# Optimization experiments

Measured on AMD Instinct MI355X. Metric: run time of the kernel, lower is better.

The kernel has to match this reference:

```python
"""Hybrid bidirectional encoder trunk (Hymba-style parallel head groups).

Each layer: RMSNorm -> one combined input projection whose columns are split
between a multi-head latent attention group (low-rank q / kv compression plus a
decoupled shared rotary key, DeepSeek-V3 style) and a grouped-query attention
group (per-head RMS-normalised q/k, 2-D axial rotary over a GRID_W-wide token
grid, Flux / Qwen-Image style). Both groups attend bidirectionally over all
positions, swept in 128-query blocks. Each group output is RMS-normalised, the
two are concatenated and sent through one output projection, then added to the
residual. A squared-ReLU MLP follows (pre-RMSNorm, residual add). 16 learned
meta tokens are prepended before layer 0 and dropped after the final RMSNorm.

Inputs:  x_prompt (BATCH, SEQ, D_MODEL), x_sample (DEC_BATCH, DEC_SEQ, D_MODEL)
Outputs: (y_prompt (BATCH, SEQ, D_MODEL), y_sample (DEC_BATCH, DEC_SEQ, D_MODEL))
"""
import jax, jax.numpy as jnp
from jax import lax
import numpy as np

D_MODEL = 1024
BATCH = 2
SEQ = 16384
DEPTH = 2
DEC_BATCH = 4
DEC_SEQ = 8192

N_META = 16
GRID_W = 64
Q_BLOCK = 128
ROPE_THETA = 10000.0
NORM_EPS = 1e-6

MLA_HEADS = 8
MLA_Q_LORA = 384
MLA_KV_LORA = 256
MLA_NOPE = 64
MLA_ROPE = 32
MLA_V = 64
MLA_QK = MLA_NOPE + MLA_ROPE
MLA_OUT = MLA_HEADS * MLA_V

GQA_HEADS = 8
GQA_KV_HEADS = 2
GQA_GROUP = GQA_HEADS // GQA_KV_HEADS
GQA_HEAD_DIM = 64
GQA_AXIS_DIM = GQA_HEAD_DIM // 2
GQA_OUT = GQA_HEADS * GQA_HEAD_DIM

MIX_WIDTH = MLA_OUT + GQA_OUT
D_FF = 4 * D_MODEL

IN_SIZES = (MLA_Q_LORA, MLA_KV_LORA, MLA_ROPE,
            GQA_HEADS * GQA_HEAD_DIM, GQA_KV_HEADS * GQA_HEAD_DIM, GQA_KV_HEADS * GQA_HEAD_DIM)
IN_COLS = sum(IN_SIZES)
IN_OFFSETS = tuple(int(v) for v in np.cumsum(IN_SIZES)[:-1])


def rms_norm(x, g):
    xf = x.astype(jnp.float32)
    y = xf * lax.rsqrt(jnp.mean(xf * xf, axis=-1, keepdims=True) + NORM_EPS)
    return (y * g.astype(jnp.float32)).astype(x.dtype)


def inv_freq(dim):
    return 1.0 / (ROPE_THETA ** (jnp.arange(0, dim, 2, dtype=jnp.float32) / dim))


def cos_sin(ang):
    a = jnp.concatenate([ang, ang], axis=-1)
    return jnp.cos(a), jnp.sin(a)


def apply_rope(x, cos, sin):
    half = x.shape[-1] // 2
    x1, x2 = x[..., :half], x[..., half:]
    rot = jnp.concatenate([-x2, x1], axis=-1)
    c = cos[None, :, None, :].astype(x.dtype)
    s = sin[None, :, None, :].astype(x.dtype)
    return x * c + rot * s


def apply_axial_rope(x, row_cs, col_cs):
    xr = apply_rope(x[..., :GQA_AXIS_DIM], *row_cs)
    xc = apply_rope(x[..., GQA_AXIS_DIM:], *col_cs)
    return jnp.concatenate([xr, xc], axis=-1)


def block_attention(q, k, v, scale):
    """Bidirectional softmax attention over all keys, 128-query blocks.
    q: (B, L, Hk, G, D); k: (B, L, Hk, D); v: (B, L, Hk, Dv) -> (B, L, Hk, G, Dv).
    The N_META leading meta queries form their own leading block."""
    B, L, Hk, G, D = q.shape
    n = L - N_META
    nb = n // Q_BLOCK

    def attend(qb):
        s = jnp.einsum('bqhgd,bkhd->bhgqk', qb, k).astype(jnp.float32) * scale
        p = jax.nn.softmax(s, axis=-1).astype(v.dtype)
        return jnp.einsum('bhgqk,bkhe->bqhge', p, v)

    o_meta = attend(q[:, :N_META])
    qr = q[:, N_META:].reshape(B, nb, Q_BLOCK, Hk, G, D)
    qr = jnp.moveaxis(qr, 1, 0)
    o_real = lax.map(attend, qr)
    o_real = jnp.moveaxis(o_real, 0, 1).reshape(B, n, Hk, G, v.shape[-1])
    return jnp.concatenate([o_meta, o_real], axis=1)


def encoder_layer(x, mla_cs, row_cs, col_cs, attn_norm_g, w_in, q_a_norm_g, w_q_b,
                  kv_a_norm_g, w_kv_b, gqa_q_norm_g, gqa_k_norm_g, mla_out_norm_g,
                  gqa_out_norm_g, w_out, mlp_norm_g, w_up, w_down):
    B, L, _ = x.shape
    h = rms_norm(x, attn_norm_g)
    proj = h @ w_in
    c_q, c_kv, k_rope, gq, gk, gv = jnp.split(proj, IN_OFFSETS, axis=-1)

    q = (rms_norm(c_q, q_a_norm_g) @ w_q_b).reshape(B, L, MLA_HEADS, MLA_QK)
    q_pe = apply_rope(q[..., MLA_NOPE:], *mla_cs)
    q_mla = jnp.concatenate([q[..., :MLA_NOPE], q_pe], axis=-1)[:, :, :, None, :]
    kv = (rms_norm(c_kv, kv_a_norm_g) @ w_kv_b).reshape(B, L, MLA_HEADS, MLA_NOPE + MLA_V)
    k_nope, v_mla = kv[..., :MLA_NOPE], kv[..., MLA_NOPE:]
    k_pe = apply_rope(k_rope[:, :, None, :], *mla_cs)
    k_mla = jnp.concatenate(
        [k_nope, jnp.broadcast_to(k_pe, (B, L, MLA_HEADS, MLA_ROPE))], axis=-1)
    o_mla = block_attention(q_mla, k_mla, v_mla, MLA_QK ** -0.5).reshape(B, L, MLA_OUT)

    gq = rms_norm(gq.reshape(B, L, GQA_HEADS, GQA_HEAD_DIM), gqa_q_norm_g)
    gk = rms_norm(gk.reshape(B, L, GQA_KV_HEADS, GQA_HEAD_DIM), gqa_k_norm_g)
    gv = gv.reshape(B, L, GQA_KV_HEADS, GQA_HEAD_DIM)
    gq = apply_axial_rope(gq, row_cs, col_cs).reshape(B, L, GQA_KV_HEADS, GQA_GROUP, GQA_HEAD_DIM)
    gk = apply_axial_rope(gk, row_cs, col_cs)
    o_gqa = block_attention(gq, gk, gv, GQA_HEAD_DIM ** -0.5).reshape(B, L, GQA_OUT)

    mixed = jnp.concatenate([rms_norm(o_mla, mla_out_norm_g),
                             rms_norm(o_gqa, gqa_out_norm_g)], axis=-1) @ w_out
    x = x + mixed

    u = rms_norm(x, mlp_norm_g) @ w_up
    return x + jnp.square(jax.nn.relu(u)) @ w_down


def run_trunk(x, meta_tokens, attn_norm_g, w_in, q_a_norm_g, w_q_b, kv_a_norm_g, w_kv_b,
              gqa_q_norm_g, gqa_k_norm_g, mla_out_norm_g, gqa_out_norm_g, w_out,
              mlp_norm_g, w_up, w_down, final_norm_g):
    B, n, _ = x.shape
    L = n + N_META
    meta = jnp.broadcast_to(meta_tokens.astype(x.dtype)[None], (B, N_META, D_MODEL))
    h = jnp.concatenate([meta, x], axis=1)

    pos = jnp.arange(L, dtype=jnp.float32)
    mla_cs = cos_sin(pos[:, None] * inv_freq(MLA_ROPE)[None, :])

    rows_n = n // GRID_W
    t_rows = jnp.repeat(jnp.arange(rows_n, dtype=jnp.float32), GRID_W)
    t_cols = jnp.tile(jnp.arange(GRID_W, dtype=jnp.float32), rows_n)
    zeros = jnp.zeros((N_META,), jnp.float32)
    f_ax = inv_freq(GQA_AXIS_DIM)
    row_cs = cos_sin(jnp.concatenate([zeros, t_rows])[:, None] * f_ax[None, :])
    col_cs = cos_sin(jnp.concatenate([zeros, t_cols])[:, None] * f_ax[None, :])

    for l in range(DEPTH):
        h = encoder_layer(h, mla_cs, row_cs, col_cs, attn_norm_g[l], w_in[l], q_a_norm_g[l],
                          w_q_b[l], kv_a_norm_g[l], w_kv_b[l], gqa_q_norm_g[l],
                          gqa_k_norm_g[l], mla_out_norm_g[l], gqa_out_norm_g[l], w_out[l],
                          mlp_norm_g[l], w_up[l], w_down[l])
    h = rms_norm(h, final_norm_g)
    return h[:, N_META:]


def setup_inputs(seed: int = 0) -> dict:
    key = jax.random.key(seed)
    ks = jax.random.split(key, 20)
    f32 = jnp.float32

    def w(k, shape, fan_in):
        return jax.random.normal(k, shape, f32) * (fan_in ** -0.5)

    def gain(k, shape):
        return 1.0 + 0.1 * jax.random.normal(k, shape, f32)

    return {
        "x_prompt": jax.random.normal(ks[0], (BATCH, SEQ, D_MODEL), f32),
        "x_sample": jax.random.normal(ks[1], (DEC_BATCH, DEC_SEQ, D_MODEL), f32),
        "meta_tokens": jax.random.normal(ks[2], (N_META, D_MODEL), f32),
        "attn_norm_g": gain(ks[3], (DEPTH, D_MODEL)),
        "w_in": w(ks[4], (DEPTH, D_MODEL, IN_COLS), D_MODEL),
        "q_a_norm_g": gain(ks[5], (DEPTH, MLA_Q_LORA)),
        "w_q_b": w(ks[6], (DEPTH, MLA_Q_LORA, MLA_HEADS * MLA_QK), MLA_Q_LORA),
        "kv_a_norm_g": gain(ks[7], (DEPTH, MLA_KV_LORA)),
        "w_kv_b": w(ks[8], (DEPTH, MLA_KV_LORA, MLA_HEADS * (MLA_NOPE + MLA_V)), MLA_KV_LORA),
        "gqa_q_norm_g": gain(ks[9], (DEPTH, GQA_HEAD_DIM)),
        "gqa_k_norm_g": gain(ks[10], (DEPTH, GQA_HEAD_DIM)),
        "mla_out_norm_g": gain(ks[11], (DEPTH, MLA_OUT)),
        "gqa_out_norm_g": gain(ks[12], (DEPTH, GQA_OUT)),
        "w_out": w(ks[13], (DEPTH, MIX_WIDTH, D_MODEL), MIX_WIDTH),
        "mlp_norm_g": gain(ks[14], (DEPTH, D_MODEL)),
        "w_up": w(ks[15], (DEPTH, D_MODEL, D_FF), D_MODEL),
        "w_down": w(ks[16], (DEPTH, D_FF, D_MODEL), D_FF),
        "final_norm_g": gain(ks[17], (D_MODEL,)),
    }


def reference(x_prompt, x_sample, meta_tokens, attn_norm_g, w_in, q_a_norm_g, w_q_b,
              kv_a_norm_g, w_kv_b, gqa_q_norm_g, gqa_k_norm_g, mla_out_norm_g,
              gqa_out_norm_g, w_out, mlp_norm_g, w_up, w_down, final_norm_g):
    y_prompt = run_trunk(x_prompt, meta_tokens, attn_norm_g, w_in, q_a_norm_g, w_q_b,
                         kv_a_norm_g, w_kv_b, gqa_q_norm_g, gqa_k_norm_g, mla_out_norm_g,
                         gqa_out_norm_g, w_out, mlp_norm_g, w_up, w_down, final_norm_g)
    y_sample = run_trunk(x_sample, meta_tokens, attn_norm_g, w_in, q_a_norm_g, w_q_b,
                         kv_a_norm_g, w_kv_b, gqa_q_norm_g, gqa_k_norm_g, mla_out_norm_g,
                         gqa_out_norm_g, w_out, mlp_norm_g, w_up, w_down, final_norm_g)
    return (y_prompt, y_sample)
```

## Files before the change

### kernel.hip

```cpp
#include <hip/hip_runtime.h>
#include <hip/hip_cooperative_groups.h>
#include <stdint.h>
#include <cstdio>
namespace cg = cooperative_groups;

#ifndef MK_MULTI
#define MK_MULTI 0
#endif

typedef unsigned short u16;
typedef short bf16x8 __attribute__((ext_vector_type(8)));
typedef float f32x16 __attribute__((ext_vector_type(16)));
typedef unsigned u32x4 __attribute__((ext_vector_type(4)));
typedef unsigned u32x2 __attribute__((ext_vector_type(2)));
typedef float f32x2v __attribute__((ext_vector_type(2)));
typedef __bf16 bf16x2v __attribute__((ext_vector_type(2)));
#define DI __device__ __forceinline__
#define MFMA(a, b, c) __builtin_amdgcn_mfma_f32_32x32x16_bf16((a), (b), (c), 0, 0, 0)

constexpr int MPAD = 66304;
constexpr int NTM = 518;
constexpr float EPS = 1e-6f;
constexpr float LOG2E = 1.4426950408889634f;
constexpr float QSCALE_M = 0.10206207261596575f * LOG2E;
constexpr float QSCALE_G = 0.125f * LOG2E;

constexpr size_t SZ_WIN = 1536ull * 1024, SZ_WQB = 768ull * 384, SZ_WKVB = 1024ull * 256, SZ_WOUT = 1024ull * 1024,
                 SZ_WUP = 4096ull * 1024, SZ_WDN = 1024ull * 4096;
constexpr size_t WO_IN = 0, WO_QB = WO_IN + SZ_WIN, WO_KVB = WO_QB + SZ_WQB, WO_OUT = WO_KVB + SZ_WKVB, WO_UP = WO_OUT + SZ_WOUT,
                 WO_DN = WO_UP + SZ_WUP, W_LAYER = WO_DN + SZ_WDN;
constexpr size_t OFF_W = 0;
constexpr size_t OFF_TAB = OFF_W + 2 * W_LAYER * 2;
constexpr size_t OFF_XMETA = OFF_TAB + 16400ull * 16 * 8;
constexpr size_t OFF_SSQ = OFF_XMETA + 96ull * 1024 * 4;
constexpr size_t OFF_CNT = OFF_SSQ + 4ull * MPAD * 4;
constexpr size_t OFF_HN = OFF_CNT + 1024;
constexpr size_t OFF_CQ = OFF_HN + (size_t)MPAD * 1024 * 2;
constexpr size_t OFF_CKV = OFF_CQ + (size_t)MPAD * 384 * 2;
constexpr size_t OFF_KN = OFF_CKV + (size_t)MPAD * 256 * 2;
constexpr size_t OFF_KPE = OFF_KN + (size_t)MPAD * 512 * 2;
constexpr size_t OFF_VMT = OFF_KPE + (size_t)MPAD * 32 * 2;
constexpr size_t OFF_QG = OFF_VMT + (size_t)MPAD * 512 * 2;
constexpr size_t OFF_KG = OFF_QG + (size_t)MPAD * 512 * 2;
constexpr size_t OFF_VGT = OFF_KG + (size_t)MPAD * 128 * 2;
constexpr size_t OFF_END = OFF_VGT + (size_t)MPAD * 128 * 2;
constexpr size_t OFF_U = OFF_CQ;
static_assert(OFF_U + (size_t)MPAD * 2048 * 2 <= OFF_END, "U fits");
static_assert(OFF_END <= 536870912ull, "workspace");

struct Params {
  const float* xp; const float* xs; const float* meta;
  const float* attn_g; const float* w_in; const float* qa_g; const float* w_qb; const float* kva_g; const float* w_kvb;
  const float* gq_g; const float* gk_g; const float* mo_g; const float* go_g; const float* w_out; const float* mlp_g;
  const float* w_up; const float* w_dn; const float* fin_g;
  float* out; char* ws;
  int phase_lo, phase_hi;
};

DI unsigned pack2(float a, float b) { f32x2v f = {a, b}; bf16x2v v = __builtin_convertvector(f, bf16x2v); return __builtin_bit_cast(unsigned, v); }
DI u16 f2bf(float a) { return (u16)(pack2(a, 0.f) & 0xffffu); }
DI void store4(u16* dst, float a, float b, float c, float d) { u32x2 v = {pack2(a, b), pack2(c, d)}; *(u32x2*)dst = v; }
DI int crow(int i, int h) { return (i & 3) + 8 * (i >> 2) + 4 * h; }
DI int swap23(int r) { return (r & 0x13) | ((r & 4) << 1) | ((r & 8) >> 1); }
DI float xhalf(float v) { return __shfl_xor(v, 32); }

DI void decode_tile(int T, int& seq, int& i) {
  if (T < 258) { seq = (T >= 129) ? 1 : 0; i = T - seq * 129; }
  else { int u = T - 258; int q = u / 65; seq = 2 + q; i = u - q * 65; }
}
DI int seq_base(int seq) { return seq < 2 ? seq * 16512 : 33024 + (seq - 2) * 8320; }

DI const float* xrow_src(const Params& p, int g, bool from_input) {
  int T = g >> 7, r = g & 127, seq, i; decode_tile(T, seq, i);
  if (i == 0) {
    if (r < 112) return nullptr;
    return from_input ? p.meta + (size_t)(r - 112) * 1024 : (const float*)(p.ws + OFF_XMETA) + (size_t)(seq * 16 + r - 112) * 1024;
  }
  int j = (i - 1) * 128 + r;
  if (seq < 2) { size_t row = (size_t)seq * 16384 + j; return from_input ? p.xp + row * 1024 : p.out + row * 1024; }
  size_t row = (size_t)(seq - 2) * 8192 + j;
  return from_input ? p.xs + row * 1024 : p.out + (32768 + row) * 1024;
}
DI float* xrow_dst(const Params& p, int g) {
  int T = g >> 7, r = g & 127, seq, i; decode_tile(T, seq, i);
  if (i == 0) {
    if (r < 112) return nullptr;
    return (float*)(p.ws + OFF_XMETA) + (size_t)(seq * 16 + r - 112) * 1024;
  }
  int j = (i - 1) * 128 + r;
  if (seq < 2) { size_t row = (size_t)seq * 16384 + j; return p.out + row * 1024; }
  size_t row = (size_t)(seq - 2) * 8192 + j;
  return p.out + (32768 + row) * 1024;
}

DI int mapcol(int kind, int n) {
  if (kind == 1) { if (n < 640) return n; if (n < 1408) return n + 32; if (n < 1440) return 640 + (n - 1408); return -1; }
  if (kind == 2) { if (n < 512) return (n >> 6) * 96 + (n & 63); int m = n - 512; return (m >> 5) * 96 + 64 + (m & 31); }
  if (kind == 3) { if (n < 512) return (n >> 6) * 128 + (n & 63); int m = n - 512; return (m >> 6) * 128 + 64 + (m & 63); }
  return n;
}
DI void prep_weight(const float* __restrict__ src, int Nsrc, u16* __restrict__ dst, int Nout, int K, const float* gA, const float* gB,
                    int ksplit, int kind, int gtid, int gthreads) {
  const int total = Nout * (K >> 3);
  for (int u = gtid; u < total; u += gthreads) {
    const int n = u % Nout, kc = u / Nout;
    const int col = mapcol(kind, n);
    const int k = kc * 8;
    float v[8];
#pragma unroll
    for (int j = 0; j < 8; ++j) {
      float x = 0.f;
      if (col >= 0) {
        x = src[(size_t)(k + j) * Nsrc + col];
        if (gA) x *= (k + j < ksplit) ? gA[k + j] : gB[k + j - ksplit];
      }
      v[j] = x;
    }
    u32x4 o = {pack2(v[0], v[1]), pack2(v[2], v[3]), pack2(v[4], v[5]), pack2(v[6], v[7])};
    *(u32x4*)(dst + (size_t)n * K + k) = o;
  }
}

DI void phase_prep(const Params& p, int tid) {
  const int gtid = blockIdx.x * 256 + tid, gthreads = gridDim.x * 256;
  u16* W = (u16*)(p.ws + OFF_W);
  for (int l = 0; l < 2; ++l) {
    u16* Wl = W + (size_t)l * W_LAYER;
    prep_weight(p.w_in + (size_t)l * 1024 * 1440, 1440, Wl + WO_IN, 1536, 1024, nullptr, nullptr, 0, 1, gtid, gthreads);
    prep_weight(p.w_qb + (size_t)l * 384 * 768, 768, Wl + WO_QB, 768, 384, p.qa_g + l * 384, p.qa_g + l * 384, 384, 2, gtid, gthreads);
    prep_weight(p.w_kvb + (size_t)l * 256 * 1024, 1024, Wl + WO_KVB, 1024, 256, p.kva_g + l * 256, p.kva_g + l * 256, 256, 3, gtid, gthreads);
    prep_weight(p.w_out + (size_t)l * 1024 * 1024, 1024, Wl + WO_OUT, 1024, 1024, p.mo_g + l * 512, p.go_g + l * 512, 512, 0, gtid, gthreads);
    prep_weight(p.w_up + (size_t)l * 1024 * 4096, 4096, Wl + WO_UP, 4096, 1024, nullptr, nullptr, 0, 0, gtid, gthreads);
    prep_weight(p.w_dn + (size_t)l * 4096 * 1024, 1024, Wl + WO_DN, 1024, 4096, nullptr, nullptr, 0, 0, gtid, gthreads);
  }
  float2* tab = (float2*)(p.ws + OFF_TAB);
  for (int u = gtid; u < 16400 * 16; u += gthreads) {
    const int pos = u >> 4, f = u & 15;
    const float invf = 1.0f / powf(10000.0f, (float)(2 * f) / 32.0f);
    const float ang = (float)pos * invf;
    const double rev = (double)ang * 0.15915494309189535;
    const double fr = rev - rint(rev);
    const float x = (float)(2.0 * fr);
    tab[u] = make_float2(cospif(x), sinpif(x));
  }
  float* xm = (float*)(p.ws + OFF_XMETA);
  for (int u = gtid; u < 96 * 1024; u += gthreads) xm[u] = p.meta[u & 16383];
  int* cnt = (int*)(p.ws + OFF_CNT);
  if (gtid < 64) cnt[gtid] = 0;
}

DI void phase_norm(const Params& p, const float* __restrict__ gain, bool from_input, bool zero_ssq, int tid) {
  const int lane = tid & 63;
  const int gw = blockIdx.x * 4 + (tid >> 6), nw = gridDim.x * 4;
  u16* HN = (u16*)(p.ws + OFF_HN);
  float* ssq = (float*)(p.ws + OFF_SSQ);
  for (int g = gw; g < MPAD; g += nw) {
    const float* xr = xrow_src(p, g, from_input);
    u16* hr = HN + (size_t)g * 1024;
    if (!xr) {
      u32x4 z = {0u, 0u, 0u, 0u};
      *(u32x4*)(hr + lane * 16) = z;
      *(u32x4*)(hr + lane * 16 + 8) = z;
    } else {
      float4 v[4];
#pragma unroll
      for (int q = 0; q < 4; ++q) v[q] = ((const float4*)xr)[lane + 64 * q];
      float ss = 0.f;
#pragma unroll
      for (int q = 0; q < 4; ++q) ss += v[q].x * v[q].x + v[q].y * v[q].y + v[q].z * v[q].z + v[q].w * v[q].w;
#pragma unroll
      for (int o = 32; o >= 1; o >>= 1) ss += __shfl_xor(ss, o);
      const float rstd = rsqrtf(ss * (1.0f / 1024.0f) + EPS);
#pragma unroll
      for (int q = 0; q < 4; ++q) {
        const float4 gg = ((const float4*)gain)[lane + 64 * q];
        store4(hr + 4 * (lane + 64 * q), v[q].x * rstd * gg.x, v[q].y * rstd * gg.y, v[q].z * rstd * gg.z, v[q].w * rstd * gg.w);
      }
    }
    if (zero_ssq && lane < 4) ssq[(size_t)lane * MPAD + g] = 0.f;
  }
}

DI void phase_final(const Params& p, int tid) {
  const int lane = tid & 63;
  const int gw = blockIdx.x * 4 + (tid >> 6), nw = gridDim.x * 4;
  for (int g = gw; g < MPAD; g += nw) {
    if (((g >> 7) == 0) || ((g >> 7) == 129) || ((g >> 7) >= 258 && ((g >> 7) - 258) % 65 == 0)) continue;
    float* xr = xrow_dst(p, g);
    float4 v[4];
#pragma unroll
    for (int q = 0; q < 4; ++q) v[q] = ((const float4*)xr)[lane + 64 * q];
    float ss = 0.f;
#pragma unroll
    for (int q = 0; q < 4; ++q) ss += v[q].x * v[q].x + v[q].y * v[q].y + v[q].z * v[q].z + v[q].w * v[q].w;
#pragma unroll
    for (int o = 32; o >= 1; o >>= 1) ss += __shfl_xor(ss, o);
    const float rstd = rsqrtf(ss * (1.0f / 1024.0f) + EPS);
#pragma unroll
    for (int q = 0; q < 4; ++q) {
      const float4 gg = ((const float4*)p.fin_g)[lane + 64 * q];
      float4 o = make_float4(v[q].x * rstd * gg.x, v[q].y * rstd * gg.y, v[q].z * rstd * gg.z, v[q].w * rstd * gg.w);
      ((float4*)xr)[lane + 64 * q] = o;
    }
  }
}

constexpr int GP = 72;
struct APLin { const u16* A; int lda; DI const u16* ptr(int row, int k0) const { return A + (size_t)row * lda + k0; } };
struct APMix { const u16* QM; const u16* QG;
  DI const u16* ptr(int row, int k0) const { return k0 < 512 ? QM + (size_t)row * 768 + (k0 >> 6) * 96 : QG + (size_t)row * 512 + (k0 - 512); } };

template <bool MIDK, class AP, class EPI>
DI void gemm_tile(const AP& ap, const u16* __restrict__ W, int ldw, int K, int m0, int n0, const EPI& epi, char* smem, float r0, float r1, int tid) {
  u16* sA = (u16*)smem;
  u16* sB = sA + 128 * GP;
  const int lane = tid & 63, wave = tid >> 6, r = lane & 31, h = lane >> 5, wm = wave >> 1, wn = wave & 1;
  const int lrow = tid >> 3, lkc = (tid & 7) * 8;
  u32x4 ra[4], rb[4];
  f32x16 acc[2][2];
#pragma unroll
  for (int a = 0; a < 2; ++a)
#pragma unroll
    for (int b = 0; b < 2; ++b)
#pragma unroll
      for (int i = 0; i < 16; ++i) acc[a][b][i] = 0.f;
  const int nk = K >> 6;
#pragma unroll
  for (int q = 0; q < 4; ++q) {
    ra[q] = *(const u32x4*)(ap.ptr(m0 + lrow + 32 * q, 0) + lkc);
    rb[q] = *(const u32x4*)(W + (size_t)(n0 + lrow + 32 * q) * ldw + lkc);
  }
  for (int kt = 0; kt < nk; ++kt) {
    __syncthreads();
#pragma unroll
    for (int q = 0; q < 4; ++q) {
      *(u32x4*)(sA + (lrow + 32 * q) * GP + lkc) = ra[q];
      *(u32x4*)(sB + (lrow + 32 * q) * GP + lkc) = rb[q];
    }
    __syncthreads();
    if (kt + 1 < nk) {
      const int k0 = (kt + 1) << 6;
#pragma unroll
      for (int q = 0; q < 4; ++q) {
        ra[q] = *(const u32x4*)(ap.ptr(m0 + lrow + 32 * q, k0) + lkc);
        rb[q] = *(const u32x4*)(W + (size_t)(n0 + lrow + 32 * q) * ldw + k0 + lkc);
      }
    }
#pragma unroll
    for (int ks = 0; ks < 4; ++ks) {
      bf16x8 wf[2], xf[2];
#pragma unroll
      for (int a = 0; a < 2; ++a) {
        wf[a] = *(const bf16x8*)(sB + (wn * 64 + a * 32 + r) * GP + ks * 16 + h * 8);
        xf[a] = *(const bf16x8*)(sA + (wm * 64 + a * 32 + r) * GP + ks * 16 + h * 8);
      }
#pragma unroll
      for (int a = 0; a < 2; ++a)
#pragma unroll
        for (int b = 0; b < 2; ++b) acc[a][b] = MFMA(wf[a], xf[b], acc[a][b]);
    }
    if (MIDK && kt == 7) {
#pragma unroll
      for (int a = 0; a < 2; ++a)
#pragma unroll
        for (int i = 0; i < 16; ++i) { acc[a][0][i] *= r0; acc[a][1][i] *= r1; }
    }
  }
  epi(acc, n0 + wn * 64, m0 + wm * 64, r, h);
}

DI void rope16(float (&v)[16], const float2* __restrict__ tabrow, int h) {
#pragma unroll
  for (int i = 0; i < 8; ++i) {
    const int f = (i & 3) + 8 * (i >> 2) + 4 * h;
    const float2 cs = tabrow[f];
    const float x1 = v[i], x2 = v[i + 8];
    v[i] = x1 * cs.x - x2 * cs.y;
    v[i + 8] = x2 * cs.x + x1 * cs.y;
  }
}

struct EpiIn {
  u16 *CQ, *CKV, *QG, *KG, *VGT, *KPE; float *ssq_q, *ssq_kv; const float *gq_g, *gk_g; const float2* tab;
  DI void operator()(f32x16 (&acc)[2][2], int nb, int mb, int r, int h) const {
    int seq, it; decode_tile(mb >> 7, seq, it);
#pragma unroll
    for (int ti = 0; ti < 2; ++ti) {
      const int g = mb + ti * 32 + r, rr = g & 127;
      if (nb < 640) {
        u16* dst = nb < 384 ? CQ + (size_t)g * 384 + nb : CKV + (size_t)g * 256 + (nb - 384);
        float ss = 0.f;
#pragma unroll
        for (int fi = 0; fi < 2; ++fi)
#pragma unroll
          for (int g4 = 0; g4 < 4; ++g4) {
            const float a0 = acc[fi][ti][4 * g4], a1 = acc[fi][ti][4 * g4 + 1], a2 = acc[fi][ti][4 * g4 + 2], a3 = acc[fi][ti][4 * g4 + 3];
            ss += a0 * a0 + a1 * a1 + a2 * a2 + a3 * a3;
            store4(dst + fi * 32 + 8 * g4 + 4 * h, a0, a1, a2, a3);
          }
        ss += xhalf(ss);
        if (h == 0) unsafeAtomicAdd((nb < 384 ? ssq_q : ssq_kv) + g, ss);
      } else if (nb < 1280) {
        const bool isq = nb < 1152;
        const float* gg = isq ? gq_g : gk_g;
        float ss = 0.f;
#pragma unroll
        for (int fi = 0; fi < 2; ++fi)
#pragma unroll
          for (int i = 0; i < 16; ++i) ss += acc[fi][ti][i] * acc[fi][ti][i];
        ss += xhalf(ss);
        const float rstd = rsqrtf(ss * (1.0f / 64.0f) + EPS);
        const float osc = isq ? QSCALE_G : 1.0f;
        int prow = 0, pcol = 0;
        if (it > 0) { const int j = (it - 1) * 128 + rr; prow = j >> 6; pcol = j & 63; }
        u16* dst = isq ? QG + (size_t)g * 512 + (nb - 640) : KG + (size_t)g * 128 + (nb - 1152);
#pragma unroll
        for (int fi = 0; fi < 2; ++fi) {
          const int pos = fi == 0 ? prow : pcol;
          float v[16];
#pragma unroll
          for (int i = 0; i < 16; ++i) v[i] = acc[fi][ti][i] * rstd * gg[fi * 32 + crow(i, h)];
          rope16(v, tab + pos * 16, h);
#pragma unroll
          for (int g4 = 0; g4 < 4; ++g4)
            store4(dst + fi * 32 + 8 * g4 + 4 * h, v[4 * g4] * osc, v[4 * g4 + 1] * osc, v[4 * g4 + 2] * osc, v[4 * g4 + 3] * osc);
        }
      } else if (nb < 1408) {
#pragma unroll
        for (int fi = 0; fi < 2; ++fi)
#pragma unroll
          for (int i = 0; i < 16; ++i) VGT[(size_t)(nb - 1280 + fi * 32 + crow(i, h)) * MPAD + g] = f2bf(acc[fi][ti][i]);
      } else if (nb == 1408) {
        int pos = 128 * it + rr - 112; pos = pos < 0 ? 0 : pos;
        float v[16];
#pragma unroll
        for (int i = 0; i < 16; ++i) v[i] = acc[0][ti][i];
        rope16(v, tab + pos * 16, h);
#pragma unroll
        for (int g4 = 0; g4 < 4; ++g4) store4(KPE + (size_t)g * 32 + 8 * g4 + 4 * h, v[4 * g4], v[4 * g4 + 1], v[4 * g4 + 2], v[4 * g4 + 3]);
      }
    }
  }
};

struct EpiQB {
  u16* QM; const float* ssq_q; const float2* tab;
  DI void operator()(f32x16 (&acc)[2][2], int nb, int mb, int r, int h) const {
    int seq, it; decode_tile(mb >> 7, seq, it);
#pragma unroll
    for (int ti = 0; ti < 2; ++ti) {
      const int g = mb + ti * 32 + r, rr = g & 127;
      const float sc = rsqrtf(ssq_q[g] * (1.0f / 384.0f) + EPS) * QSCALE_M;
      if (nb < 512) {
        u16* dst = QM + (size_t)g * 768 + (nb >> 6) * 96;
#pragma unroll
        for (int fi = 0; fi < 2; ++fi)
#pragma unroll
          for (int g4 = 0; g4 < 4; ++g4)
            store4(dst + fi * 32 + 8 * g4 + 4 * h, acc[fi][ti][4 * g4] * sc, acc[fi][ti][4 * g4 + 1] * sc, acc[fi][ti][4 * g4 + 2] * sc, acc[fi][ti][4 * g4 + 3] * sc);
      } else {
        int pos = 128 * it + rr - 112; pos = pos < 0 ? 0 : pos;
#pragma unroll
        for (int fi = 0; fi < 2; ++fi) {
          const int head = ((nb - 512) >> 5) + fi;
          float v[16];
#pragma unroll
          for (int i = 0; i < 16; ++i) v[i] = acc[fi][ti][i] * sc;
          rope16(v, tab + pos * 16, h);
          u16* dst = QM + (size_t)g * 768 + head * 96 + 64;
#pragma unroll
          for (int g4 = 0; g4 < 4; ++g4) store4(dst + 8 * g4 + 4 * h, v[4 * g4], v[4 * g4 + 1], v[4 * g4 + 2], v[4 * g4 + 3]);
        }
      }
    }
  }
};

struct EpiKVB {
  u16 *KN, *VMT; const float* ssq_kv;
  DI void operator()(f32x16 (&acc)[2][2], int nb, int mb, int r, int h) const {
#pragma unroll
    for (int ti = 0; ti < 2; ++ti) {
      const int g = mb + ti * 32 + r;
      const float sc = rsqrtf(ssq_kv[g] * (1.0f / 256.0f) + EPS);
      if (nb < 512) {
        u16* dst = KN + (size_t)g * 512 + nb;
#pragma unroll
        for (int fi = 0; fi < 2; ++fi)
#pragma unroll
          for (int g4 = 0; g4 < 4; ++g4)
            store4(dst + fi * 32 + 8 * g4 + 4 * h, acc[fi][ti][4 * g4] * sc, acc[fi][ti][4 * g4 + 1] * sc, acc[fi][ti][4 * g4 + 2] * sc, acc[fi][ti][4 * g4 + 3] * sc);
      } else {
#pragma unroll
        for (int fi = 0; fi < 2; ++fi)
#pragma unroll
          for (int i = 0; i < 16; ++i) VMT[(size_t)(nb - 512 + fi * 32 + crow(i, h)) * MPAD + g] = f2bf(acc[fi][ti][i] * sc);
      }
    }
  }
};

struct EpiRes {
  const Params* p; bool from_input; float fin0, fin1;
  DI void operator()(f32x16 (&acc)[2][2], int nb, int mb, int r, int h) const {
#pragma unroll
    for (int ti = 0; ti < 2; ++ti) {
      const int g = mb + ti * 32 + r;
      const float sc = ti == 0 ? fin0 : fin1;
      const float* xs = xrow_src(*p, g, from_input);
      float* xd = xrow_dst(*p, g);
      if (xd) {
#pragma unroll
        for (int fi = 0; fi < 2; ++fi)
#pragma unroll
          for (int g4 = 0; g4 < 4; ++g4) {
            const int c = nb + fi * 32 + 8 * g4 + 4 * h;
            float4 x = *(const float4*)(xs + c);
            x.x += acc[fi][ti][4 * g4] * sc; x.y += acc[fi][ti][4 * g4 + 1] * sc; x.z += acc[fi][ti][4 * g4 + 2] * sc; x.w += acc[fi][ti][4 * g4 + 3] * sc;
            *(float4*)(xd + c) = x;
          }
      }
    }
  }
};

struct EpiUp {
  u16* U; int ncol0;
  DI void operator()(f32x16 (&acc)[2][2], int nb, int mb, int r, int h) const {
#pragma unroll
    for (int ti = 0; ti < 2; ++ti) {
      const int g = mb + ti * 32 + r;
      u16* dst = U + (size_t)g * 2048 + (nb - ncol0);
#pragma unroll
      for (int fi = 0; fi < 2; ++fi)
#pragma unroll
        for (int g4 = 0; g4 < 4; ++g4) {
          float a0 = fmaxf(acc[fi][ti][4 * g4], 0.f), a1 = fmaxf(acc[fi][ti][4 * g4 + 1], 0.f), a2 = fmaxf(acc[fi][ti][4 * g4 + 2], 0.f), a3 = fmaxf(acc[fi][ti][4 * g4 + 3], 0.f);
          store4(dst + fi * 32 + 8 * g4 + 4 * h, a0 * a0, a1 * a1, a2 * a2, a3 * a3);
        }
    }
  }
};

template <int DQK>
DI void attn_item(const u16* __restrict__ Qb, int qpitch, const u16* __restrict__ Kb, int kpitch, const u16* __restrict__ KPEb,
                  const u16* __restrict__ Vt, float* __restrict__ ssq, int rowq0, int rowk0, int nt, char* smem, int tid) {
  constexpr int KP = DQK + 8, NKS = DQK / 16, KCH = DQK / 8, NKL = 64 * KCH / 256;
  u16* sK = (u16*)smem;
  u16* sV = sK + 64 * KP;
  const int lane = tid & 63, wave = tid >> 6, r = lane & 31, h = lane >> 5;
  bf16x8 qf[NKS];
  const int myrow = rowq0 + wave * 32 + r;
  {
    const u16* qrow = Qb + (size_t)myrow * qpitch + h * 8;
#pragma unroll
    for (int ks = 0; ks < NKS; ++ks) qf[ks] = *(const bf16x8*)(qrow + ks * 16);
  }
  f32x16 o[2];
#pragma unroll
  for (int a = 0; a < 2; ++a)
#pragma unroll
    for (int i = 0; i < 16; ++i) o[a][i] = 0.f;
  float m = -1e30f, l = 0.f;
  u32x4 rk[NKL], rv[2];
  const int sr = swap23(r);
#pragma unroll
  for (int q = 0; q < NKL; ++q) {
    const int c = tid + 256 * q, row = c / KCH, cc = c % KCH;
    const u16* src = (DQK == 96 && cc >= 8) ? KPEb + (size_t)(rowk0 + row) * 32 + (cc - 8) * 8 : Kb + (size_t)(rowk0 + row) * kpitch + cc * 8;
    rk[q] = *(const u32x4*)src;
  }
#pragma unroll
  for (int q = 0; q < 2; ++q) {
    const int c = tid + 256 * q, dv = c >> 3, kc = c & 7;
    rv[q] = *(const u32x4*)(Vt + (size_t)dv * MPAD + rowk0 + kc * 8);
  }
  for (int t = 0; t < nt; ++t) {
    __syncthreads();
#pragma unroll
    for (int q = 0; q < NKL; ++q) {
      const int c = tid + 256 * q, row = c / KCH, cc = c % KCH;
      *(u32x4*)(sK + row * KP + cc * 8) = rk[q];
    }
#pragma unroll
    for (int q = 0; q < 2; ++q) {
      const int c = tid + 256 * q, dv = c >> 3, kc = c & 7;
      *(u32x4*)(sV + dv * GP + kc * 8) = rv[q];
    }
    __syncthreads();
    if (t + 1 < nt) {
      const int row0 = rowk0 + (t + 1) * 64;
#pragma unroll
      for (int q = 0; q < NKL; ++q) {
        const int c = tid + 256 * q, row = c / KCH, cc = c % KCH;
        const u16* src = (DQK == 96 && cc >= 8) ? KPEb + (size_t)(row0 + row) * 32 + (cc - 8) * 8 : Kb + (size_t)(row0 + row) * kpitch + cc * 8;
        rk[q] = *(const u32x4*)src;
      }
#pragma unroll
      for (int q = 0; q < 2; ++q) {
        const int c = tid + 256 * q, dv = c >> 3, kc = c & 7;
        rv[q] = *(const u32x4*)(Vt + (size_t)dv * MPAD + row0 + kc * 8);
      }
    }
    f32x16 s[2];
#pragma unroll
    for (int kb = 0; kb < 2; ++kb) {
#pragma unroll
      for (int i = 0; i < 16; ++i) s[kb][i] = 0.f;
#pragma unroll
      for (int ks = 0; ks < NKS; ++ks) {
        const bf16x8 a = *(const bf16x8*)(sK + (kb * 32 + sr) * KP + ks * 16 + h * 8);
        s[kb] = MFMA(a, qf[ks], s[kb]);
      }
    }
    if (t == 0) {
#pragma unroll
      for (int i = 0; i < 16; ++i) {
        s[0][i] = -1e30f;
        if (swap23(crow(i, h)) < 16) s[1][i] = -1e30f;
      }
    }
    float mx = s[0][0];
#pragma unroll
    for (int kb = 0; kb < 2; ++kb)
#pragma unroll
      for (int i = 0; i < 16; ++i) mx = fmaxf(mx, s[kb][i]);
    mx = fmaxf(mx, xhalf(mx));
    const float mn = fmaxf(m, mx);
    const float alpha = __builtin_amdgcn_exp2f(m - mn);
    m = mn;
    float psum = 0.f;
#pragma unroll
    for (int kb = 0; kb < 2; ++kb)
#pragma unroll
      for (int i = 0; i < 16; ++i) { const float pv = __builtin_amdgcn_exp2f(s[kb][i] - mn); s[kb][i] = pv; psum += pv; }
    l = l * alpha + psum;
#pragma unroll
    for (int a = 0; a < 2; ++a)
#pragma unroll
      for (int i = 0; i < 16; ++i) o[a][i] *= alpha;
#pragma unroll
    for (int kb = 0; kb < 2; ++kb)
#pragma unroll
      for (int s2 = 0; s2 < 2; ++s2) {
        u32x4 pk = {pack2(s[kb][8 * s2], s[kb][8 * s2 + 1]), pack2(s[kb][8 * s2 + 2], s[kb][8 * s2 + 3]),
                    pack2(s[kb][8 * s2 + 4], s[kb][8 * s2 + 5]), pack2(s[kb][8 * s2 + 6], s[kb][8 * s2 + 7])};
        const bf16x8 pf = __builtin_bit_cast(bf16x8, pk);
#pragma unroll
        for (int db = 0; db < 2; ++db) {
          const bf16x8 a = *(const bf16x8*)(sV + (db * 32 + r) * GP + kb * 32 + s2 * 16 + h * 8);
          o[db] = MFMA(a, pf, o[db]);
        }
      }
  }
  l += xhalf(l);
  const float inv = 1.0f / l;
  float ss = 0.f;
  u16* orow = (u16*)Qb + (size_t)myrow * qpitch;
#pragma unroll
  for (int db = 0; db < 2; ++db)
#pragma unroll
    for (int g4 = 0; g4 < 4; ++g4) {
      const float a0 = o[db][4 * g4] * inv, a1 = o[db][4 * g4 + 1] * inv, a2 = o[db][4 * g4 + 2] * inv, a3 = o[db][4 * g4 + 3] * inv;
      ss += a0 * a0 + a1 * a1 + a2 * a2 + a3 * a3;
      store4(orow + db * 32 + 8 * g4 + 4 * h, a0, a1, a2, a3);
    }
  ss += xhalf(ss);
  if (h == 0) unsafeAtomicAdd(ssq + myrow, ss);
}

constexpr int N_ITEMS = 8288;
DI void phase_attn(const Params& p, int layer, char* smem, int* s_item, int tid) {
  int* cnt = (int*)(p.ws + OFF_CNT) + layer;
  u16* QM = (u16*)(p.ws + OFF_HN);
  const u16* KN = (const u16*)(p.ws + OFF_KN);
  const u16* KPE = (const u16*)(p.ws + OFF_KPE);
  const u16* VMT = (const u16*)(p.ws + OFF_VMT);
  u16* QG = (u16*)(p.ws + OFF_QG);
  const u16* KG = (const u16*)(p.ws + OFF_KG);
  const u16* VGT = (const u16*)(p.ws + OFF_VGT);
  float* ssq = (float*)(p.ws + OFF_SSQ);
  for (;;) {
    if (tid == 0) *s_item = atomicAdd(cnt, 1);
    __syncthreads();
    const int it = *s_item;
    __syncthreads();
    if (it >= N_ITEMS) break;
    int grp, seq, head, qi, nt;
    if (it < 4128) { grp = it / 2064; const int u = it - grp * 2064; const int sh = u / 129; qi = u - sh * 129; seq = sh >> 3; head = sh & 7; nt = 257; }
    else { const int u0 = it - 4128; grp = u0 / 2080; const int u = u0 - grp * 2080; const int sh = u / 65; qi = u - sh * 65; seq = 2 + (sh >> 3); head = sh & 7; nt = 129; }
    const int P = seq_base(seq);
    if (grp == 0)
      attn_item<96>(QM + head * 96, 768, KN + head * 64, 512, KPE, VMT + (size_t)head * 64 * MPAD, ssq + 2 * (size_t)MPAD, P + qi * 128, P + 64, nt, smem, tid);
    else
      attn_item<64>(QG + head * 64, 512, KG + (head >> 2) * 64, 128, nullptr, VGT + (size_t)(head >> 2) * 64 * MPAD, ssq + 3 * (size_t)MPAD, P + qi * 128, P + 64, nt, smem, tid);
  }
}

__global__ void __launch_bounds__(256, 2) mega(Params pin) {
  __shared__ __attribute__((aligned(16))) char smem[2 * 128 * GP * 2];
  __shared__ int s_item;
  const int G = gridDim.x, b = blockIdx.x;
  const int vb = ((G & 7) == 0) ? ((b & 7) * (G >> 3) + (b >> 3)) : b;
  for (int ph = pin.phase_lo; ph < pin.phase_hi; ++ph) {
    if (ph > pin.phase_lo) cg::this_grid().sync();
    Params p = pin;
    asm volatile("" : "+s"(p.xp), "+s"(p.xs), "+s"(p.meta), "+s"(p.attn_g), "+s"(p.w_in), "+s"(p.qa_g), "+s"(p.w_qb), "+s"(p.kva_g), "+s"(p.w_kvb), "+s"(p.gq_g));
    asm volatile("" : "+s"(p.gk_g), "+s"(p.mo_g), "+s"(p.go_g), "+s"(p.w_out), "+s"(p.mlp_g), "+s"(p.w_up), "+s"(p.w_dn), "+s"(p.fin_g), "+s"(p.out), "+s"(p.ws));
    int tid = threadIdx.x;
    asm volatile("" : "+v"(tid));
    const int lane = tid & 63, wave = tid >> 6, r = lane & 31;
    float* ssq = (float*)(p.ws + OFF_SSQ);
    const float2* tab = (const float2*)(p.ws + OFF_TAB);
    if (ph == 0) { phase_prep(p, tid); continue; }
    if (ph == 21) { phase_final(p, tid); continue; }
    const int layer = (ph - 1) / 10, sub = (ph - 1) % 10;
    const u16* Wl = (const u16*)(p.ws + OFF_W) + (size_t)layer * W_LAYER;
    if (sub == 0) {
      phase_norm(p, p.attn_g + layer * 1024, layer == 0, true, tid);
    } else if (sub == 1) {
      EpiIn e; e.CQ = (u16*)(p.ws + OFF_CQ); e.CKV = (u16*)(p.ws + OFF_CKV); e.QG = (u16*)(p.ws + OFF_QG); e.KG = (u16*)(p.ws + OFF_KG);
      e.VGT = (u16*)(p.ws + OFF_VGT); e.KPE = (u16*)(p.ws + OFF_KPE); e.ssq_q = ssq; e.ssq_kv = ssq + MPAD;
      e.gq_g = p.gq_g + layer * 64; e.gk_g = p.gk_g + layer * 64; e.tab = tab;
      APLin ap{(const u16*)(p.ws + OFF_HN), 1024};
      for (int t = vb; t < NTM * 12; t += G) { const int mt = t / 12, nt = t - mt * 12; gemm_tile<false>(ap, Wl + WO_IN, 1024, 1024, mt * 128, nt * 128, e, smem, 1.f, 1.f, tid); }
    } else if (sub == 2) {
      EpiQB e2; e2.QM = (u16*)(p.ws + OFF_HN); e2.ssq_q = ssq; e2.tab = tab;
      EpiKVB e3; e3.KN = (u16*)(p.ws + OFF_KN); e3.VMT = (u16*)(p.ws + OFF_VMT); e3.ssq_kv = ssq + MPAD;
      APLin a2{(const u16*)(p.ws + OFF_CQ), 384};
      APLin a3{(const u16*)(p.ws + OFF_CKV), 256};
      for (int t = vb; t < NTM * 14; t += G) {
        if (t < NTM * 6) { const int mt = t / 6, nt = t - mt * 6; gemm_tile<false>(a2, Wl + WO_QB, 384, 384, mt * 128, nt * 128, e2, smem, 1.f, 1.f, tid); }
        else { const int u = t - NTM * 6; const int mt = u >> 3, nt = u & 7; gemm_tile<false>(a3, Wl + WO_KVB, 256, 256, mt * 128, nt * 128, e3, smem, 1.f, 1.f, tid); }
      }
    } else if (sub == 3) {
      phase_attn(p, layer, smem, &s_item, tid);
    } else if (sub == 4) {
      APMix ap{(const u16*)(p.ws + OFF_HN), (const u16*)(p.ws + OFF_QG)};
      for (int t = vb; t < NTM * 8; t += G) {
        const int mt = t >> 3, nt = t & 7;
        const int g0 = mt * 128 + (wave >> 1) * 64 + r;
        const float ra0 = rsqrtf(ssq[2 * (size_t)MPAD + g0] * (1.0f / 512.0f) + EPS), rg0 = rsqrtf(ssq[3 * (size_t)MPAD + g0] * (1.0f / 512.0f) + EPS);
        const float ra1 = rsqrtf(ssq[2 * (size_t)MPAD + g0 + 32] * (1.0f / 512.0f) + EPS), rg1 = rsqrtf(ssq[3 * (size_t)MPAD + g0 + 32] * (1.0f / 512.0f) + EPS);
        EpiRes e; e.p = &p; e.from_input = (layer == 0); e.fin0 = rg0; e.fin1 = rg1;
        gemm_tile<true>(ap, Wl + WO_OUT, 1024, 1024, mt * 128, nt * 128, e, smem, ra0 / rg0, ra1 / rg1, tid);
      }
    } else if (sub == 5) {
      phase_norm(p, p.mlp_g + layer * 1024, false, false, tid);
    } else if (sub == 6 || sub == 8) {
      const int half = (sub - 6) >> 1;
      EpiUp e; e.U = (u16*)(p.ws + OFF_U); e.ncol0 = half * 2048;
      APLin ap{(const u16*)(p.ws + OFF_HN), 1024};
      for (int t = vb; t < NTM * 16; t += G) { const int mt = t >> 4, nt = t & 15; gemm_tile<false>(ap, Wl + WO_UP, 1024, 1024, mt * 128, half * 2048 + nt * 128, e, smem, 1.f, 1.f, tid); }
    } else {
      const int half = (sub - 7) >> 1;
      EpiRes e; e.p = &p; e.from_input = false; e.fin0 = 1.f; e.fin1 = 1.f;
      APLin ap{(const u16*)(p.ws + OFF_U), 2048};
      for (int t = vb; t < NTM * 8; t += G) { const int mt = t >> 3, nt = t & 7; gemm_tile<false>(ap, Wl + WO_DN + half * 2048, 4096, 2048, mt * 128, nt * 128, e, smem, 1.f, 1.f, tid); }
    }
  }
}

extern "C" void kernel_launch(void* const* d_in, const int* in_sizes, int n_in, void* d_out, int out_size, void* d_ws, size_t ws_size,
                              hipStream_t stream) {
  static int grid_blocks = 0;
  if (!grid_blocks) {
    int dev = 0, cus = 0, per_cu = 0;
    hipGetDevice(&dev);
    hipDeviceGetAttribute(&cus, hipDeviceAttributeMultiprocessorCount, dev);
    hipOccupancyMaxActiveBlocksPerMultiprocessor(&per_cu, mega, 256, 0);
    if (per_cu > 2) per_cu = 2;
    if (per_cu < 1) per_cu = 1;
    grid_blocks = cus * per_cu;
  }
  Params p{};
  p.xp = (const float*)d_in[0]; p.xs = (const float*)d_in[1]; p.meta = (const float*)d_in[2];
  p.attn_g = (const float*)d_in[3]; p.w_in = (const float*)d_in[4]; p.qa_g = (const float*)d_in[5]; p.w_qb = (const float*)d_in[6];
  p.kva_g = (const float*)d_in[7]; p.w_kvb = (const float*)d_in[8]; p.gq_g = (const float*)d_in[9]; p.gk_g = (const float*)d_in[10];
  p.mo_g = (const float*)d_in[11]; p.go_g = (const float*)d_in[12]; p.w_out = (const float*)d_in[13]; p.mlp_g = (const float*)d_in[14];
  p.w_up = (const float*)d_in[15]; p.w_dn = (const float*)d_in[16]; p.fin_g = (const float*)d_in[17];
  p.out = (float*)d_out; p.ws = (char*)d_ws;
#if MK_MULTI
  for (int ph = 0; ph < 22; ++ph) {
    p.phase_lo = ph; p.phase_hi = ph + 1;
    hipLaunchKernelGGL(mega, dim3(grid_blocks), dim3(256), 0, stream, p);
  }
#else
  p.phase_lo = 0; p.phase_hi = 22;
  void* args[] = {&p};
  hipError_t e = hipLaunchCooperativeKernel((void*)mega, dim3(grid_blocks), dim3(256), args, 0, stream);
  if (e != hipSuccess) fprintf(stderr, "cooperative launch failed: %s (grid %d)\n", hipGetErrorString(e), grid_blocks);
#endif
}
```

Measured before the change: 17.58 ms.

## Stage GEMM epilogues through LDS, double-buffer attention, restructure MLP split, add probe steps

GEMM epilogues now write the accumulator tile into LDS per wave and then emit coalesced 16-byte row stores for CQ/CKV/QM/KN/U and the residual updates. The attention loop is rebuilt around a context struct with double-buffered K/V in LDS, prefetching two tiles ahead, and a lazy max-rescale that only rescales when the running max grows past a threshold. The MLP is split by row halves with full 4096-wide U instead of column halves, so the down projection runs with K=4096 in one pass. It also adds optional dry-run probe phases under PROBE_MASK (off by default) that re-run a phase without its epilogue for timing. Tradeoffs are larger LDS use, an extra __syncthreads per tile, and more complicated control flow.

```diff
diff --git a/kernel.hip b/kernel.hip
--- a/kernel.hip
+++ b/kernel.hip
@@ -4,6 +4,9 @@
 #include <cstdio>
 namespace cg = cooperative_groups;
 
+#ifndef PROBE_MASK
+#define PROBE_MASK 0
+#endif
 #ifndef MK_MULTI
 #define MK_MULTI 0
 #endif
@@ -16,6 +19,7 @@
 typedef float f32x2v __attribute__((ext_vector_type(2)));
 typedef __bf16 bf16x2v __attribute__((ext_vector_type(2)));
 #define DI __device__ __forceinline__
+#define WAVE_LDS_FENCE() asm volatile("s_waitcnt lgkmcnt(0)" ::: "memory")
 #define MFMA(a, b, c) __builtin_amdgcn_mfma_f32_32x32x16_bf16((a), (b), (c), 0, 0, 0)
 
 constexpr int MPAD = 66304;
@@ -45,7 +49,7 @@
 constexpr size_t OFF_VGT = OFF_KG + (size_t)MPAD * 128 * 2;
 constexpr size_t OFF_END = OFF_VGT + (size_t)MPAD * 128 * 2;
 constexpr size_t OFF_U = OFF_CQ;
-static_assert(OFF_U + (size_t)MPAD * 2048 * 2 <= OFF_END, "U fits");
+static_assert(OFF_U + (size_t)259 * 128 * 4096 * 2 <= OFF_END, "U fits");
 static_assert(OFF_END <= 536870912ull, "workspace");
 
 struct Params {
@@ -54,7 +58,7 @@
   const float* gq_g; const float* gk_g; const float* mo_g; const float* go_g; const float* w_out; const float* mlp_g;
   const float* w_up; const float* w_dn; const float* fin_g;
   float* out; char* ws;
-  int phase_lo, phase_hi;
+  int phase_lo, phase_hi, probe, pad_;
 };
 
 DI unsigned pack2(float a, float b) { f32x2v f = {a, b}; bf16x2v v = __builtin_convertvector(f, bf16x2v); return __builtin_bit_cast(unsigned, v); }
@@ -211,7 +215,7 @@
   DI const u16* ptr(int row, int k0) const { return k0 < 512 ? QM + (size_t)row * 768 + (k0 >> 6) * 96 : QG + (size_t)row * 512 + (k0 - 512); } };
 
 template <bool MIDK, class AP, class EPI>
-DI void gemm_tile(const AP& ap, const u16* __restrict__ W, int ldw, int K, int m0, int n0, const EPI& epi, char* smem, float r0, float r1, int tid) {
+DI void gemm_tile(const AP& ap, const u16* __restrict__ W, int ldw, int K, int m0, int n0, const EPI& epi, char* smem, float r0, float r1, int tid, bool dry) {
   u16* sA = (u16*)smem;
   u16* sB = sA + 128 * GP;
   const int lane = tid & 63, wave = tid >> 6, r = lane & 31, h = lane >> 5, wm = wave >> 1, wn = wave & 1;
@@ -266,7 +270,31 @@
         for (int i = 0; i < 16; ++i) { acc[a][0][i] *= r0; acc[a][1][i] *= r1; }
     }
   }
-  epi(acc, n0 + wn * 64, m0 + wm * 64, r, h);
+  __syncthreads();
+  if (!dry) epi(acc, n0 + wn * 64, m0 + wm * 64, lane, (u16*)smem + wave * 64 * GP);
+}
+
+struct ColId { DI int operator()(int ch) const { return ch * 8; } };
+struct ColRope { DI int operator()(int ch) const { return (ch >> 2) * 96 + (ch & 3) * 8; } };
+
+template <class COLF>
+DI void stage_store(f32x16 (&acc)[2][2], u16* wl, int lane, u16* dst0, size_t pitch, const COLF& colf) {
+  const int r = lane & 31, h = lane >> 5;
+#pragma unroll
+  for (int rb = 0; rb < 2; ++rb)
+#pragma unroll
+    for (int lb = 0; lb < 2; ++lb)
+#pragma unroll
+      for (int g4 = 0; g4 < 4; ++g4)
+        store4(wl + (lb * 32 + r) * GP + rb * 32 + 8 * g4 + 4 * h, acc[rb][lb][4 * g4], acc[rb][lb][4 * g4 + 1], acc[rb][lb][4 * g4 + 2], acc[rb][lb][4 * g4 + 3]);
+  WAVE_LDS_FENCE();
+#pragma unroll
+  for (int it = 0; it < 8; ++it) {
+    const int row = it * 8 + (lane >> 3), ch = lane & 7;
+    const u32x4 v = *(const u32x4*)(wl + row * GP + ch * 8);
+    *(u32x4*)(dst0 + (size_t)row * pitch + colf(ch)) = v;
+  }
+  WAVE_LDS_FENCE();
 }
 
 DI void rope16(float (&v)[16], const float2* __restrict__ tabrow, int h) {
@@ -282,22 +310,18 @@
 
 struct EpiIn {
   u16 *CQ, *CKV, *QG, *KG, *VGT, *KPE; float *ssq_q, *ssq_kv; const float *gq_g, *gk_g; const float2* tab;
-  DI void operator()(f32x16 (&acc)[2][2], int nb, int mb, int r, int h) const {
+  DI void operator()(f32x16 (&acc)[2][2], int nb, int mb, int lane, u16* wl) const {
+    const int r = lane & 31, h = lane >> 5;
     int seq, it; decode_tile(mb >> 7, seq, it);
 #pragma unroll
     for (int ti = 0; ti < 2; ++ti) {
       const int g = mb + ti * 32 + r, rr = g & 127;
       if (nb < 640) {
-        u16* dst = nb < 384 ? CQ + (size_t)g * 384 + nb : CKV + (size_t)g * 256 + (nb - 384);
         float ss = 0.f;
 #pragma unroll
         for (int fi = 0; fi < 2; ++fi)
 #pragma unroll
-          for (int g4 = 0; g4 < 4; ++g4) {
-            const float a0 = acc[fi][ti][4 * g4], a1 = acc[fi][ti][4 * g4 + 1], a2 = acc[fi][ti][4 * g4 + 2], a3 = acc[fi][ti][4 * g4 + 3];
-            ss += a0 * a0 + a1 * a1 + a2 * a2 + a3 * a3;
-            store4(dst + fi * 32 + 8 * g4 + 4 * h, a0, a1, a2, a3);
-          }
+          for (int i = 0; i < 16; ++i) ss += acc[fi][ti][i] * acc[fi][ti][i];
         ss += xhalf(ss);
         if (h == 0) unsafeAtomicAdd((nb < 384 ? ssq_q : ssq_kv) + g, ss);
       } else if (nb < 1280) {
@@ -340,56 +364,56 @@
         for (int g4 = 0; g4 < 4; ++g4) store4(KPE + (size_t)g * 32 + 8 * g4 + 4 * h, v[4 * g4], v[4 * g4 + 1], v[4 * g4 + 2], v[4 * g4 + 3]);
       }
     }
+    if (nb < 384) stage_store(acc, wl, lane, CQ + (size_t)mb * 384 + nb, 384, ColId());
+    else if (nb < 640) stage_store(acc, wl, lane, CKV + (size_t)mb * 256 + (nb - 384), 256, ColId());
   }
 };
 
 struct EpiQB {
   u16* QM; const float* ssq_q; const float2* tab;
-  DI void operator()(f32x16 (&acc)[2][2], int nb, int mb, int r, int h) const {
+  DI void operator()(f32x16 (&acc)[2][2], int nb, int mb, int lane, u16* wl) const {
+    const int r = lane & 31, h = lane >> 5;
     int seq, it; decode_tile(mb >> 7, seq, it);
 #pragma unroll
     for (int ti = 0; ti < 2; ++ti) {
       const int g = mb + ti * 32 + r, rr = g & 127;
       const float sc = rsqrtf(ssq_q[g] * (1.0f / 384.0f) + EPS) * QSCALE_M;
       if (nb < 512) {
-        u16* dst = QM + (size_t)g * 768 + (nb >> 6) * 96;
 #pragma unroll
         for (int fi = 0; fi < 2; ++fi)
 #pragma unroll
-          for (int g4 = 0; g4 < 4; ++g4)
-            store4(dst + fi * 32 + 8 * g4 + 4 * h, acc[fi][ti][4 * g4] * sc, acc[fi][ti][4 * g4 + 1] * sc, acc[fi][ti][4 * g4 + 2] * sc, acc[fi][ti][4 * g4 + 3] * sc);
+          for (int i = 0; i < 16; ++i) acc[fi][ti][i] *= sc;
       } else {
         int pos = 128 * it + rr - 112; pos = pos < 0 ? 0 : pos;
 #pragma unroll
         for (int fi = 0; fi < 2; ++fi) {
-          const int head = ((nb - 512) >> 5) + fi;
           float v[16];
 #pragma unroll
           for (int i = 0; i < 16; ++i) v[i] = acc[fi][ti][i] * sc;
           rope16(v, tab + pos * 16, h);
-          u16* dst = QM + (size_t)g * 768 + head * 96 + 64;
-#pragma unroll
-          for (int g4 = 0; g4 < 4; ++g4) store4(dst + 8 * g4 + 4 * h, v[4 * g4], v[4 * g4 + 1], v[4 * g4 + 2], v[4 * g4 + 3]);
+#pragma unroll
+          for (int i = 0; i < 16; ++i) acc[fi][ti][i] = v[i];
         }
       }
     }
+    if (nb < 512) stage_store(acc, wl, lane, QM + (size_t)mb * 768 + (nb >> 6) * 96, 768, ColId());
+    else stage_store(acc, wl, lane, QM + (size_t)mb * 768 + ((nb - 512) >> 5) * 96 + 64, 768, ColRope());
   }
 };
 
 struct EpiKVB {
   u16 *KN, *VMT; const float* ssq_kv;
-  DI void operator()(f32x16 (&acc)[2][2], int nb, int mb, int r, int h) const {
+  DI void operator()(f32x16 (&acc)[2][2], int nb, int mb, int lane, u16* wl) const {
+    const int r = lane & 31, h = lane >> 5;
 #pragma unroll
     for (int ti = 0; ti < 2; ++ti) {
       const int g = mb + ti * 32 + r;
       const float sc = rsqrtf(ssq_kv[g] * (1.0f / 256.0f) + EPS);
       if (nb < 512) {
-        u16* dst = KN + (size_t)g * 512 + nb;
 #pragma unroll
         for (int fi = 0; fi < 2; ++fi)
 #pragma unroll
-          for (int g4 = 0; g4 < 4; ++g4)
-            store4(dst + fi * 32 + 8 * g4 + 4 * h, acc[fi][ti][4 * g4] * sc, acc[fi][ti][4 * g4 + 1] * sc, acc[fi][ti][4 * g4 + 2] * sc, acc[fi][ti][4 * g4 + 3] * sc);
+          for (int i = 0; i < 16; ++i) acc[fi][ti][i] *= sc;
       } else {
 #pragma unroll
         for (int fi = 0; fi < 2; ++fi)
@@ -397,162 +421,220 @@
           for (int i = 0; i < 16; ++i) VMT[(size_t)(nb - 512 + fi * 32 + crow(i, h)) * MPAD + g] = f2bf(acc[fi][ti][i] * sc);
       }
     }
+    if (nb < 512) stage_store(acc, wl, lane, KN + (size_t)mb * 512 + nb, 512, ColId());
   }
 };
 
+DI void res_bases(const Params& p, int mt, bool from_input, const float*& sb, float*& db, int& minrow) {
+  int seq, it; decode_tile(mt, seq, it);
+  float* xm = (float*)(p.ws + OFF_XMETA);
+  if (it == 0) {
+    minrow = 112;
+    db = xm + ((ptrdiff_t)seq * 16 - 112) * 1024;
+    sb = from_input ? p.meta - 112 * 1024 : db;
+  } else {
+    minrow = 0;
+    const size_t row = seq < 2 ? (size_t)seq * 16384 + (size_t)(it - 1) * 128 : 32768 + (size_t)(seq - 2) * 8192 + (size_t)(it - 1) * 128;
+    db = p.out + row * 1024;
+    sb = from_input ? (seq < 2 ? p.xp + row * 1024 : p.xs + (row - 32768) * 1024) : db;
+  }
+}
+
 struct EpiRes {
-  const Params* p; bool from_input; float fin0, fin1;
-  DI void operator()(f32x16 (&acc)[2][2], int nb, int mb, int r, int h) const {
-#pragma unroll
-    for (int ti = 0; ti < 2; ++ti) {
-      const int g = mb + ti * 32 + r;
-      const float sc = ti == 0 ? fin0 : fin1;
-      const float* xs = xrow_src(*p, g, from_input);
-      float* xd = xrow_dst(*p, g);
-      if (xd) {
-#pragma unroll
-        for (int fi = 0; fi < 2; ++fi)
-#pragma unroll
-          for (int g4 = 0; g4 < 4; ++g4) {
-            const int c = nb + fi * 32 + 8 * g4 + 4 * h;
-            float4 x = *(const float4*)(xs + c);
-            x.x += acc[fi][ti][4 * g4] * sc; x.y += acc[fi][ti][4 * g4 + 1] * sc; x.z += acc[fi][ti][4 * g4 + 2] * sc; x.w += acc[fi][ti][4 * g4 + 3] * sc;
-            *(float4*)(xd + c) = x;
-          }
-      }
+  const float* sb; float* db; int minrow; float fin0, fin1;
+  DI void operator()(f32x16 (&acc)[2][2], int nb, int mb, int lane, u16* wl) const {
+    const int r = lane & 31, h = lane >> 5, mbl = mb & 127;
+    float* wf = (float*)wl;
+#pragma unroll
+    for (int fi = 0; fi < 2; ++fi) {
+#pragma unroll
+      for (int ti = 0; ti < 2; ++ti) {
+        const float sc = ti == 0 ? fin0 : fin1;
+#pragma unroll
+        for (int g4 = 0; g4 < 4; ++g4) {
+          float4 o = make_float4(acc[fi][ti][4 * g4] * sc, acc[fi][ti][4 * g4 + 1] * sc, acc[fi][ti][4 * g4 + 2] * sc, acc[fi][ti][4 * g4 + 3] * sc);
+          *(float4*)(wf + (ti * 32 + r) * 36 + 8 * g4 + 4 * h) = o;
+        }
+      }
+      WAVE_LDS_FENCE();
+#pragma unroll
+      for (int it = 0; it < 8; ++it) {
+        const int row = it * 8 + (lane >> 3), ch = lane & 7;
+        const float4 a = *(const float4*)(wf + row * 36 + ch * 4);
+        const int trow = mbl + row;
+        if (trow >= minrow) {
+          const size_t off = (size_t)trow * 1024 + nb + fi * 32 + ch * 4;
+          float4 x = *(const float4*)(sb + off);
+          x.x += a.x; x.y += a.y; x.z += a.z; x.w += a.w;
+          *(float4*)(db + off) = x;
+        }
+      }
+      WAVE_LDS_FENCE();
     }
   }
 };
 
 struct EpiUp {
-  u16* U; int ncol0;
-  DI void operator()(f32x16 (&acc)[2][2], int nb, int mb, int r, int h) const {
-#pragma unroll
-    for (int ti = 0; ti < 2; ++ti) {
-      const int g = mb + ti * 32 + r;
-      u16* dst = U + (size_t)g * 2048 + (nb - ncol0);
+  u16* U0;
+  DI void operator()(f32x16 (&acc)[2][2], int nb, int mb, int lane, u16* wl) const {
+#pragma unroll
+    for (int ti = 0; ti < 2; ++ti)
 #pragma unroll
       for (int fi = 0; fi < 2; ++fi)
 #pragma unroll
-        for (int g4 = 0; g4 < 4; ++g4) {
-          float a0 = fmaxf(acc[fi][ti][4 * g4], 0.f), a1 = fmaxf(acc[fi][ti][4 * g4 + 1], 0.f), a2 = fmaxf(acc[fi][ti][4 * g4 + 2], 0.f), a3 = fmaxf(acc[fi][ti][4 * g4 + 3], 0.f);
-          store4(dst + fi * 32 + 8 * g4 + 4 * h, a0 * a0, a1 * a1, a2 * a2, a3 * a3);
+        for (int i = 0; i < 16; ++i) { const float a = fmaxf(acc[fi][ti][i], 0.f); acc[fi][ti][i] = a * a; }
+    stage_store(acc, wl, lane, U0 + (size_t)mb * 4096 + nb, 4096, ColId());
+  }
+};
+
+constexpr float ATT_THR = 8.0f;
+
+template <int DQK>
+struct AttnCtx {
+  static constexpr int KP = DQK + 8, NKS = DQK / 16, KCH = DQK / 8, NKL = 64 * KCH / 256, KBUF = 64 * KP, VBUF = 64 * GP;
+  const u16 *Kb, *KPEb, *Vt; int kpitch, rowk0, nt, tid, r, h, sr;
+  u16 *sK, *sV;
+  bf16x8 qf[NKS];
+  f32x16 o[2];
+  float mref, l;
+  u32x4 rk[NKL], rv[2];
+
+  int koff[NKL], voff[2];
+  DI void init_offs() {
+#pragma unroll
+    for (int q = 0; q < NKL; ++q) {
+      const int c = tid + 256 * q, row = c / KCH, cc = c % KCH;
+      koff[q] = (DQK == 96 && cc >= 8) ? row * 32 + (cc - 8) * 8 : row * kpitch + cc * 8;
+    }
+#pragma unroll
+    for (int q = 0; q < 2; ++q) { const int c = tid + 256 * q, dv = c >> 3, kc = c & 7; voff[q] = dv * MPAD + kc * 8; }
+  }
+  DI void gload_k(int t) {
+    const int row0 = rowk0 + t * 64;
+    const u16* kt = Kb + (size_t)row0 * kpitch;
+    const u16* pt = KPEb + (size_t)row0 * 32;
+#pragma unroll
+    for (int q = 0; q < NKL; ++q) {
+      const int c = tid + 256 * q, cc = c % KCH;
+      rk[q] = *(const u32x4*)(((DQK == 96 && cc >= 8) ? pt : kt) + koff[q]);
+    }
+  }
+  DI void gload_v(int t) {
+    const u16* vt = Vt + (rowk0 + t * 64);
+#pragma unroll
+    for (int q = 0; q < 2; ++q) rv[q] = *(const u32x4*)(vt + voff[q]);
+  }
+  DI void sstore_k(int buf) {
+#pragma unroll
+    for (int q = 0; q < NKL; ++q) {
+      const int c = tid + 256 * q, row = c / KCH, cc = c % KCH;
+      *(u32x4*)(sK + buf * KBUF + row * KP + cc * 8) = rk[q];
+    }
+  }
+  DI void sstore_v(int buf) {
+#pragma unroll
+    for (int q = 0; q < 2; ++q) {
+      const int c = tid + 256 * q, dv = c >> 3, kc = c & 7;
+      *(u32x4*)(sV + buf * VBUF + dv * GP + kc * 8) = rv[q];
+    }
+  }
+  DI void qk(int buf, f32x16 (&s)[2]) {
+    const u16* kb = sK + buf * KBUF + sr * KP + h * 8;
+#pragma unroll
+    for (int kb2 = 0; kb2 < 2; ++kb2) {
+#pragma unroll
+      for (int i = 0; i < 16; ++i) s[kb2][i] = 0.f;
+#pragma unroll
+      for (int ks = 0; ks < NKS; ++ks) {
+        const bf16x8 a = *(const bf16x8*)(kb + kb2 * 32 * KP + ks * 16);
+        s[kb2] = MFMA(a, qf[ks], s[kb2]);
+      }
+    }
+  }
+  template <int PAR>
+  DI void step(int t, f32x16 (&cur)[2], f32x16 (&nxt)[2]) {
+    if (t + 1 < nt) { sstore_k(PAR ^ 1); gload_v(t + 1); }
+    __syncthreads();
+    if (t + 1 < nt) qk(PAR ^ 1, nxt);
+    float mx = fmaxf(cur[0][0], cur[1][0]);
+#pragma unroll
+    for (int i = 1; i < 16; ++i) mx = fmaxf(fmaxf(cur[0][i], cur[1][i]), mx);
+    if (__builtin_amdgcn_ballot_w64(mx > mref + ATT_THR) != 0ull) {
+      mx = fmaxf(mx, xhalf(mx));
+      const float mn = fmaxf(mref, mx);
+      const float alpha = __builtin_amdgcn_exp2f(mref - mn);
+      mref = mn;
+      l *= alpha;
+#pragma unroll
+      for (int a = 0; a < 2; ++a)
+#pragma unroll
+        for (int i = 0; i < 16; ++i) o[a][i] *= alpha;
+    }
+    float psum = 0.f;
+#pragma unroll
+    for (int kb2 = 0; kb2 < 2; ++kb2)
+#pragma unroll
+      for (int i = 0; i < 16; ++i) { const float pv = __builtin_amdgcn_exp2f(cur[kb2][i] - mref); cur[kb2][i] = pv; psum += pv; }
+    l += psum;
+    if (t + 2 < nt) gload_k(t + 2);
+    const u16* vb = sV + PAR * VBUF + r * GP + h * 8;
+#pragma unroll
+    for (int kb2 = 0; kb2 < 2; ++kb2)
+#pragma unroll
+      for (int s2 = 0; s2 < 2; ++s2) {
+        u32x4 pk = {pack2(cur[kb2][8 * s2], cur[kb2][8 * s2 + 1]), pack2(cur[kb2][8 * s2 + 2], cur[kb2][8 * s2 + 3]),
+                    pack2(cur[kb2][8 * s2 + 4], cur[kb2][8 * s2 + 5]), pack2(cur[kb2][8 * s2 + 6], cur[kb2][8 * s2 + 7])};
+        const bf16x8 pf = __builtin_bit_cast(bf16x8, pk);
+#pragma unroll
+        for (int db = 0; db < 2; ++db) {
+          const bf16x8 a = *(const bf16x8*)(vb + db * 32 * GP + kb2 * 32 + s2 * 16);
+          o[db] = MFMA(a, pf, o[db]);
         }
-    }
+      }
+    if (t + 1 < nt) sstore_v(PAR ^ 1);
   }
 };
 
 template <int DQK>
 DI void attn_item(const u16* __restrict__ Qb, int qpitch, const u16* __restrict__ Kb, int kpitch, const u16* __restrict__ KPEb,
-                  const u16* __restrict__ Vt, float* __restrict__ ssq, int rowq0, int rowk0, int nt, char* smem, int tid) {
-  constexpr int KP = DQK + 8, NKS = DQK / 16, KCH = DQK / 8, NKL = 64 * KCH / 256;
-  u16* sK = (u16*)smem;
-  u16* sV = sK + 64 * KP;
+                  const u16* __restrict__ Vt, float* __restrict__ ssq, int rowq0, int rowk0, int nt, char* smem, int tid, bool dry) {
+  typedef AttnCtx<DQK> C;
+  C c;
   const int lane = tid & 63, wave = tid >> 6, r = lane & 31, h = lane >> 5;
-  bf16x8 qf[NKS];
+  c.Kb = Kb; c.KPEb = KPEb; c.Vt = Vt; c.kpitch = kpitch; c.rowk0 = rowk0; c.nt = nt; c.tid = tid; c.r = r; c.h = h; c.sr = swap23(r);
+  c.sK = (u16*)smem; c.sV = c.sK + 2 * C::KBUF;
+  c.init_offs();
   const int myrow = rowq0 + wave * 32 + r;
   {
     const u16* qrow = Qb + (size_t)myrow * qpitch + h * 8;
 #pragma unroll
-    for (int ks = 0; ks < NKS; ++ks) qf[ks] = *(const bf16x8*)(qrow + ks * 16);
-  }
-  f32x16 o[2];
+    for (int ks = 0; ks < C::NKS; ++ks) c.qf[ks] = *(const bf16x8*)(qrow + ks * 16);
+  }
 #pragma unroll
   for (int a = 0; a < 2; ++a)
 #pragma unroll
-    for (int i = 0; i < 16; ++i) o[a][i] = 0.f;
-  float m = -1e30f, l = 0.f;
-  u32x4 rk[NKL], rv[2];
-  const int sr = swap23(r);
-#pragma unroll
-  for (int q = 0; q < NKL; ++q) {
-    const int c = tid + 256 * q, row = c / KCH, cc = c % KCH;
-    const u16* src = (DQK == 96 && cc >= 8) ? KPEb + (size_t)(rowk0 + row) * 32 + (cc - 8) * 8 : Kb + (size_t)(rowk0 + row) * kpitch + cc * 8;
-    rk[q] = *(const u32x4*)src;
-  }
-#pragma unroll
-  for (int q = 0; q < 2; ++q) {
-    const int c = tid + 256 * q, dv = c >> 3, kc = c & 7;
-    rv[q] = *(const u32x4*)(Vt + (size_t)dv * MPAD + rowk0 + kc * 8);
-  }
-  for (int t = 0; t < nt; ++t) {
-    __syncthreads();
-#pragma unroll
-    for (int q = 0; q < NKL; ++q) {
-      const int c = tid + 256 * q, row = c / KCH, cc = c % KCH;
-      *(u32x4*)(sK + row * KP + cc * 8) = rk[q];
-    }
-#pragma unroll
-    for (int q = 0; q < 2; ++q) {
-      const int c = tid + 256 * q, dv = c >> 3, kc = c & 7;
-      *(u32x4*)(sV + dv * GP + kc * 8) = rv[q];
-    }
-    __syncthreads();
-    if (t + 1 < nt) {
-      const int row0 = rowk0 + (t + 1) * 64;
-#pragma unroll
-      for (int q = 0; q < NKL; ++q) {
-        const int c = tid + 256 * q, row = c / KCH, cc = c % KCH;
-        const u16* src = (DQK == 96 && cc >= 8) ? KPEb + (size_t)(row0 + row) * 32 + (cc - 8) * 8 : Kb + (size_t)(row0 + row) * kpitch + cc * 8;
-        rk[q] = *(const u32x4*)src;
-      }
-#pragma unroll
-      for (int q = 0; q < 2; ++q) {
-        const int c = tid + 256 * q, dv = c >> 3, kc = c & 7;
-        rv[q] = *(const u32x4*)(Vt + (size_t)dv * MPAD + row0 + kc * 8);
-      }
-    }
-    f32x16 s[2];
-#pragma unroll
-    for (int kb = 0; kb < 2; ++kb) {
-#pragma unroll
-      for (int i = 0; i < 16; ++i) s[kb][i] = 0.f;
-#pragma unroll
-      for (int ks = 0; ks < NKS; ++ks) {
-        const bf16x8 a = *(const bf16x8*)(sK + (kb * 32 + sr) * KP + ks * 16 + h * 8);
-        s[kb] = MFMA(a, qf[ks], s[kb]);
-      }
-    }
-    if (t == 0) {
-#pragma unroll
-      for (int i = 0; i < 16; ++i) {
-        s[0][i] = -1e30f;
-        if (swap23(crow(i, h)) < 16) s[1][i] = -1e30f;
-      }
-    }
-    float mx = s[0][0];
-#pragma unroll
-    for (int kb = 0; kb < 2; ++kb)
-#pragma unroll
-      for (int i = 0; i < 16; ++i) mx = fmaxf(mx, s[kb][i]);
-    mx = fmaxf(mx, xhalf(mx));
-    const float mn = fmaxf(m, mx);
-    const float alpha = __builtin_amdgcn_exp2f(m - mn);
-    m = mn;
-    float psum = 0.f;
-#pragma unroll
-    for (int kb = 0; kb < 2; ++kb)
-#pragma unroll
-      for (int i = 0; i < 16; ++i) { const float pv = __builtin_amdgcn_exp2f(s[kb][i] - mn); s[kb][i] = pv; psum += pv; }
-    l = l * alpha + psum;
-#pragma unroll
-    for (int a = 0; a < 2; ++a)
-#pragma unroll
-      for (int i = 0; i < 16; ++i) o[a][i] *= alpha;
-#pragma unroll
-    for (int kb = 0; kb < 2; ++kb)
-#pragma unroll
-      for (int s2 = 0; s2 < 2; ++s2) {
-        u32x4 pk = {pack2(s[kb][8 * s2], s[kb][8 * s2 + 1]), pack2(s[kb][8 * s2 + 2], s[kb][8 * s2 + 3]),
-                    pack2(s[kb][8 * s2 + 4], s[kb][8 * s2 + 5]), pack2(s[kb][8 * s2 + 6], s[kb][8 * s2 + 7])};
-        const bf16x8 pf = __builtin_bit_cast(bf16x8, pk);
-#pragma unroll
-        for (int db = 0; db < 2; ++db) {
-          const bf16x8 a = *(const bf16x8*)(sV + (db * 32 + r) * GP + kb * 32 + s2 * 16 + h * 8);
-          o[db] = MFMA(a, pf, o[db]);
-        }
-      }
-  }
+    for (int i = 0; i < 16; ++i) c.o[a][i] = 0.f;
+  c.mref = -1e30f; c.l = 0.f;
+  f32x16 sa[2], sb[2];
+  c.gload_k(0); c.gload_v(0);
+  __syncthreads();
+  c.sstore_k(0); c.sstore_v(0);
+  if (nt > 1) c.gload_k(1);
+  __syncthreads();
+  c.qk(0, sa);
+#pragma unroll
+  for (int i = 0; i < 16; ++i) {
+    sa[0][i] = -1e30f;
+    if (swap23(crow(i, h)) < 16) sa[1][i] = -1e30f;
+  }
+  int t = 0;
+  for (; t + 1 < nt; t += 2) {
+    c.template step<0>(t, sa, sb);
+    c.template step<1>(t + 1, sb, sa);
+  }
+  if (t < nt) c.template step<0>(t, sa, sb);
+  if (dry) return;
+  float l = c.l;
   l += xhalf(l);
   const float inv = 1.0f / l;
   float ss = 0.f;
@@ -561,7 +643,7 @@
   for (int db = 0; db < 2; ++db)
 #pragma unroll
     for (int g4 = 0; g4 < 4; ++g4) {
-      const float a0 = o[db][4 * g4] * inv, a1 = o[db][4 * g4 + 1] * inv, a2 = o[db][4 * g4 + 2] * inv, a3 = o[db][4 * g4 + 3] * inv;
+      const float a0 = c.o[db][4 * g4] * inv, a1 = c.o[db][4 * g4 + 1] * inv, a2 = c.o[db][4 * g4 + 2] * inv, a3 = c.o[db][4 * g4 + 3] * inv;
       ss += a0 * a0 + a1 * a1 + a2 * a2 + a3 * a3;
       store4(orow + db * 32 + 8 * g4 + 4 * h, a0, a1, a2, a3);
     }
@@ -570,8 +652,8 @@
 }
 
 constexpr int N_ITEMS = 8288;
-DI void phase_attn(const Params& p, int layer, char* smem, int* s_item, int tid) {
-  int* cnt = (int*)(p.ws + OFF_CNT) + layer;
+DI void phase_attn(const Params& p, int layer, char* smem, int* s_item, int tid, bool dry) {
+  int* cnt = (int*)(p.ws + OFF_CNT) + layer + (dry ? 2 : 0);
   u16* QM = (u16*)(p.ws + OFF_HN);
   const u16* KN = (const u16*)(p.ws + OFF_KN);
   const u16* KPE = (const u16*)(p.ws + OFF_KPE);
@@ -591,19 +673,28 @@
     else { const int u0 = it - 4128; grp = u0 / 2080; const int u = u0 - grp * 2080; const int sh = u / 65; qi = u - sh * 65; seq = 2 + (sh >> 3); head = sh & 7; nt = 129; }
     const int P = seq_base(seq);
     if (grp == 0)
-      attn_item<96>(QM + head * 96, 768, KN + head * 64, 512, KPE, VMT + (size_t)head * 64 * MPAD, ssq + 2 * (size_t)MPAD, P + qi * 128, P + 64, nt, smem, tid);
+      attn_item<96>(QM + head * 96, 768, KN + head * 64, 512, KPE, VMT + (size_t)head * 64 * MPAD, ssq + 2 * (size_t)MPAD, P + qi * 128, P + 64, nt, smem, tid, dry);
     else
-      attn_item<64>(QG + head * 64, 512, KG + (head >> 2) * 64, 128, nullptr, VGT + (size_t)(head >> 2) * 64 * MPAD, ssq + 3 * (size_t)MPAD, P + qi * 128, P + 64, nt, smem, tid);
+      attn_item<64>(QG + head * 64, 512, KG + (head >> 2) * 64, 128, nullptr, VGT + (size_t)(head >> 2) * 64 * MPAD, ssq + 3 * (size_t)MPAD, P + qi * 128, P + 64, nt, smem, tid, dry);
   }
 }
 
 __global__ void __launch_bounds__(256, 2) mega(Params pin) {
-  __shared__ __attribute__((aligned(16))) char smem[2 * 128 * GP * 2];
+  __shared__ __attribute__((aligned(16))) char smem[2 * 64 * 104 * 2 + 2 * 64 * GP * 2];
   __shared__ int s_item;
   const int G = gridDim.x, b = blockIdx.x;
   const int vb = ((G & 7) == 0) ? ((b & 7) * (G >> 3) + (b >> 3)) : b;
-  for (int ph = pin.phase_lo; ph < pin.phase_hi; ++ph) {
-    if (ph > pin.phase_lo) cg::this_grid().sync();
+  for (int st = pin.phase_lo; st < pin.phase_hi; ++st) {
+    int ph; bool dry = false;
+    if (st == 0) ph = 0;
+    else if (st == 41) ph = 21;
+    else {
+      const int u = st - 1, lay = u / 20, v = u - lay * 20, sb = v >> 1;
+      dry = (v & 1) == 0;
+      if (dry && !((pin.probe >> sb) & 1)) continue;
+      ph = 1 + lay * 10 + sb;
+    }
+    if (st > pin.phase_lo) cg::this_grid().sync();
     Params p = pin;
     asm volatile("" : "+s"(p.xp), "+s"(p.xs), "+s"(p.meta), "+s"(p.attn_g), "+s"(p.w_in), "+s"(p.qa_g), "+s"(p.w_qb), "+s"(p.kva_g), "+s"(p.w_kvb), "+s"(p.gq_g));
     asm volatile("" : "+s"(p.gk_g), "+s"(p.mo_g), "+s"(p.go_g), "+s"(p.w_out), "+s"(p.mlp_g), "+s"(p.w_up), "+s"(p.w_dn), "+s"(p.fin_g), "+s"(p.out), "+s"(p.ws));
@@ -623,18 +714,18 @@
       e.VGT = (u16*)(p.ws + OFF_VGT); e.KPE = (u16*)(p.ws + OFF_KPE); e.ssq_q = ssq; e.ssq_kv = ssq + MPAD;
       e.gq_g = p.gq_g + layer * 64; e.gk_g = p.gk_g + layer * 64; e.tab = tab;
       APLin ap{(const u16*)(p.ws + OFF_HN), 1024};
-      for (int t = vb; t < NTM * 12; t += G) { const int mt = t / 12, nt = t - mt * 12; gemm_tile<false>(ap, Wl + WO_IN, 1024, 1024, mt * 128, nt * 128, e, smem, 1.f, 1.f, tid); }
+      for (int t = vb; t < NTM * 12; t += G) { const int mt = t / 12, nt = t - mt * 12; gemm_tile<false>(ap, Wl + WO_IN, 1024, 1024, mt * 128, nt * 128, e, smem, 1.f, 1.f, tid, dry); }
     } else if (sub == 2) {
       EpiQB e2; e2.QM = (u16*)(p.ws + OFF_HN); e2.ssq_q = ssq; e2.tab = tab;
       EpiKVB e3; e3.KN = (u16*)(p.ws + OFF_KN); e3.VMT = (u16*)(p.ws + OFF_VMT); e3.ssq_kv = ssq + MPAD;
       APLin a2{(const u16*)(p.ws + OFF_CQ), 384};
       APLin a3{(const u16*)(p.ws + OFF_CKV), 256};
       for (int t = vb; t < NTM * 14; t += G) {
-        if (t < NTM * 6) { const int mt = t / 6, nt = t - mt * 6; gemm_tile<false>(a2, Wl + WO_QB, 384, 384, mt * 128, nt * 128, e2, smem, 1.f, 1.f, tid); }
-        else { const int u = t - NTM * 6; const int mt = u >> 3, nt = u & 7; gemm_tile<false>(a3, Wl + WO_KVB, 256, 256, mt * 128, nt * 128, e3, smem, 1.f, 1.f, tid); }
+        if (t < NTM * 6) { const int mt = t / 6, nt = t - mt * 6; gemm_tile<false>(a2, Wl + WO_QB, 384, 384, mt * 128, nt * 128, e2, smem, 1.f, 1.f, tid, dry); }
+        else { const int u = t - NTM * 6; const int mt = u >> 3, nt = u & 7; gemm_tile<false>(a3, Wl + WO_KVB, 256, 256, mt * 128, nt * 128, e3, smem, 1.f, 1.f, tid, dry); }
       }
     } else if (sub == 3) {
-      phase_attn(p, layer, smem, &s_item, tid);
+      phase_attn(p, layer, smem, &s_item, tid, dry);
     } else if (sub == 4) {
       APMix ap{(const u16*)(p.ws + OFF_HN), (const u16*)(p.ws + OFF_QG)};
       for (int t = vb; t < NTM * 8; t += G) {
@@ -642,21 +733,24 @@
         const int g0 = mt * 128 + (wave >> 1) * 64 + r;
         const float ra0 = rsqrtf(ssq[2 * (size_t)MPAD + g0] * (1.0f / 512.0f) + EPS), rg0 = rsqrtf(ssq[3 * (size_t)MPAD + g0] * (1.0f / 512.0f) + EPS);
         const float ra1 = rsqrtf(ssq[2 * (size_t)MPAD + g0 + 32] * (1.0f / 512.0f) + EPS), rg1 = rsqrtf(ssq[3 * (size_t)MPAD + g0 + 32] * (1.0f / 512.0f) + EPS);
-        EpiRes e; e.p = &p; e.from_input = (layer == 0); e.fin0 = rg0; e.fin1 = rg1;
-        gemm_tile<true>(ap, Wl + WO_OUT, 1024, 1024, mt * 128, nt * 128, e, smem, ra0 / rg0, ra1 / rg1, tid);
+        EpiRes e; res_bases(p, mt, layer == 0, e.sb, e.db, e.minrow); e.fin0 = rg0; e.fin1 = rg1;
+        gemm_tile<true>(ap, Wl + WO_OUT, 1024, 1024, mt * 128, nt * 128, e, smem, ra0 / rg0, ra1 / rg1, tid, dry);
       }
     } else if (sub == 5) {
       phase_norm(p, p.mlp_g + layer * 1024, false, false, tid);
     } else if (sub == 6 || sub == 8) {
-      const int half = (sub - 6) >> 1;
-      EpiUp e; e.U = (u16*)(p.ws + OFF_U); e.ncol0 = half * 2048;
+      const int mh = (sub - 6) >> 1;
+      EpiUp e; e.U0 = (u16*)(p.ws + OFF_U) - (size_t)mh * 259 * 128 * 4096;
       APLin ap{(const u16*)(p.ws + OFF_HN), 1024};
-      for (int t = vb; t < NTM * 16; t += G) { const int mt = t >> 4, nt = t & 15; gemm_tile<false>(ap, Wl + WO_UP, 1024, 1024, mt * 128, half * 2048 + nt * 128, e, smem, 1.f, 1.f, tid); }
+      for (int t = vb; t < 259 * 32; t += G) { const int mt = mh * 259 + (t >> 5), nt = t & 31; gemm_tile<false>(ap, Wl + WO_UP, 1024, 1024, mt * 128, nt * 128, e, smem, 1.f, 1.f, tid, dry); }
     } else {
-      const int half = (sub - 7) >> 1;
-      EpiRes e; e.p = &p; e.from_input = false; e.fin0 = 1.f; e.fin1 = 1.f;
-      APLin ap{(const u16*)(p.ws + OFF_U), 2048};
-      for (int t = vb; t < NTM * 8; t += G) { const int mt = t >> 3, nt = t & 7; gemm_tile<false>(ap, Wl + WO_DN + half * 2048, 4096, 2048, mt * 128, nt * 128, e, smem, 1.f, 1.f, tid); }
+      const int mh = (sub - 7) >> 1;
+      APLin ap{(const u16*)(p.ws + OFF_U) - (size_t)mh * 259 * 128 * 4096, 4096};
+      for (int t = vb; t < 259 * 8; t += G) {
+        const int mt = mh * 259 + (t >> 3), nt = t & 7;
+        EpiRes e; res_bases(p, mt, false, e.sb, e.db, e.minrow); e.fin0 = 1.f; e.fin1 = 1.f;
+        gemm_tile<false>(ap, Wl + WO_DN, 4096, 4096, mt * 128, nt * 128, e, smem, 1.f, 1.f, tid, dry);
+      }
     }
   }
 }
@@ -681,12 +775,13 @@
   p.w_up = (const float*)d_in[15]; p.w_dn = (const float*)d_in[16]; p.fin_g = (const float*)d_in[17];
   p.out = (float*)d_out; p.ws = (char*)d_ws;
 #if MK_MULTI
-  for (int ph = 0; ph < 22; ++ph) {
-    p.phase_lo = ph; p.phase_hi = ph + 1;
+  for (int ph = 0; ph < 42; ++ph) {
+    p.phase_lo = ph; p.phase_hi = ph + 1; p.probe = PROBE_MASK;
+    if (ph > 0 && ph < 41 && ((ph - 1) & 1) == 0 && !((PROBE_MASK >> (((ph - 1) % 20) >> 1)) & 1)) continue;
     hipLaunchKernelGGL(mega, dim3(grid_blocks), dim3(256), 0, stream, p);
   }
 #else
-  p.phase_lo = 0; p.phase_hi = 22;
+  p.phase_lo = 0; p.phase_hi = 42; p.probe = PROBE_MASK;
   void* args[] = {&p};
   hipError_t e = hipLaunchCooperativeKernel((void*)mega, dim3(grid_blocks), dim3(256), args, 0, stream);
   if (e != hipSuccess) fprintf(stderr, "cooperative launch failed: %s (grid %d)\n", hipGetErrorString(e), grid_blocks);
```

After: 16.50 ms. 6.1% less time.
